# Optimization experiments

Hardware: AMD Instinct MI355X
Metric: run time of the kernel (lower is better)

## Reference

```python
"""Two-layer interleaved hybrid streaming-encoder trunk (chunk-causal, CHUNK = 64).

Layer i uses token mixer (i mod 2): layer 0 = multi-scale retention (RetNet,
chunkwise-recurrent form), layer 1 = Mamba-2 SSD mixer (grouped B/C, causal
depthwise conv, SiLU gate, chunked scan). Every layer is followed by a dense
squared-ReLU MLP. Every sub-layer uses sandwich RMSNorm:
    h = h + RMSNorm_post(sublayer(RMSNorm_pre(h))).

Inputs : x (BATCH, SEQ, D_MODEL) float32 plus per-layer parameters (stacked on a
         leading layer axis per parameter family).
Output : (BATCH, SEQ, D_MODEL).
"""
import math
import jax, jax.numpy as jnp
from jax import lax

D_MODEL = 2048
BATCH = 2
SEQ = 8192
DEPTH = 2

CHUNK = 64
N_MIXERS = 2
N_RET_LAYERS = (DEPTH + 1) // 2
N_SSD_LAYERS = DEPTH // 2
RMS_EPS = 1e-6

RET_HEAD_DK = 256
RET_HEADS = D_MODEL // RET_HEAD_DK
RET_QK = RET_HEADS * RET_HEAD_DK
RET_HEAD_DV = 2 * RET_HEAD_DK
RET_V = RET_HEADS * RET_HEAD_DV
RET_IN = 2 * RET_QK + 2 * RET_V
ROPE_BASE = 10000.0
GN_EPS = 1e-5

SSD_EXPAND = 2
SSD_D_INNER = SSD_EXPAND * D_MODEL
SSD_HEADDIM = 64
SSD_HEADS = SSD_D_INNER // SSD_HEADDIM
SSD_GROUPS = 8
SSD_HEADS_PER_GROUP = SSD_HEADS // SSD_GROUPS
SSD_STATE = 128
SSD_CONV_W = 4
SSD_CONV_DIM = SSD_D_INNER + 2 * SSD_GROUPS * SSD_STATE
SSD_IN = SSD_D_INNER + SSD_CONV_DIM + SSD_HEADS
SSD_NORM_GROUPS = SSD_GROUPS

D_FF = 4 * D_MODEL


def rms_norm(x, w):
    xf = x.astype(jnp.float32)
    y = xf * lax.rsqrt(jnp.mean(xf * xf, axis=-1, keepdims=True) + RMS_EPS)
    return (y * w.astype(jnp.float32)).astype(x.dtype)


def to_chunks(t):
    b, s = t.shape[:2]
    return jnp.moveaxis(t.reshape(b, s // CHUNK, CHUNK, *t.shape[2:]), 1, 0)


def from_chunks(t):
    t = jnp.moveaxis(t, 0, 1)
    return t.reshape(t.shape[0], t.shape[1] * t.shape[2], *t.shape[3:])


def rotary(t, pos):
    half = t.shape[-1] // 2
    inv_freq = ROPE_BASE ** (-jnp.arange(half, dtype=jnp.float32) / half)
    ang = pos.astype(jnp.float32)[:, None] * inv_freq[None, :]
    cos = jnp.cos(ang)[None, :, None, :]
    sin = jnp.sin(ang)[None, :, None, :]
    t1, t2 = t[..., :half], t[..., half:]
    return jnp.concatenate([t1 * cos - t2 * sin, t1 * sin + t2 * cos], axis=-1)


def retention_mixer(u, w_in, gn_w, w_out):
    """Multi-scale retention, chunkwise-recurrent, chunk-causal.
    Within a chunk: decay gamma^|n-m| (whole chunk visible); across chunks the
    standard RetNet recurrence R_i = gamma^B R_{i-1} + K^T (V * zeta)."""
    b, s, _ = u.shape
    f32 = jnp.float32
    proj = u @ w_in
    q, k, v, g = jnp.split(proj, [RET_QK, 2 * RET_QK, 2 * RET_QK + RET_V], axis=-1)
    pos = jnp.arange(s)
    q = rotary(q.astype(f32).reshape(b, s, RET_HEADS, RET_HEAD_DK), pos)
    k = rotary(k.astype(f32).reshape(b, s, RET_HEADS, RET_HEAD_DK), pos) * (RET_HEAD_DK ** -0.5)
    v = v.astype(f32).reshape(b, s, RET_HEADS, RET_HEAD_DV)

    log_gamma = jnp.log1p(-jnp.exp2(-5.0 - jnp.arange(RET_HEADS, dtype=f32)))
    idx = jnp.arange(CHUNK, dtype=f32)
    dist = jnp.abs(idx[:, None] - idx[None, :])
    dmat = jnp.exp(dist[None] * log_gamma[:, None, None])
    xi = jnp.exp((idx[:, None] + 1.0) * log_gamma[None, :])
    zeta = jnp.exp((CHUNK - 1.0 - idx)[:, None] * log_gamma[None, :])
    chunk_decay = jnp.exp(CHUNK * log_gamma)

    def step(state, inp):
        qc, kc, vc = inp
        scores = jnp.einsum('blhd,bmhd->bhlm', qc, kc) * dmat[None]
        inner = jnp.einsum('bhlm,bmhv->blhv', scores, vc)
        cross = jnp.einsum('blhd,bhdv->blhv', qc, state) * xi[None, :, :, None]
        state = state * chunk_decay[None, :, None, None] + jnp.einsum(
            'bmhd,bmhv->bhdv', kc * zeta[None, :, :, None], vc)
        return state, inner + cross

    state0 = jnp.zeros((b, RET_HEADS, RET_HEAD_DK, RET_HEAD_DV), f32)
    _, o = lax.scan(step, state0, (to_chunks(q), to_chunks(k), to_chunks(v)))
    o = from_chunks(o)
    mu = jnp.mean(o, axis=-1, keepdims=True)
    var = jnp.mean(jnp.square(o - mu), axis=-1, keepdims=True)
    o = ((o - mu) * lax.rsqrt(var + GN_EPS)).reshape(b, s, RET_V) * gn_w.astype(f32)
    y = jax.nn.silu(g.astype(f32)) * o
    return y.astype(u.dtype) @ w_out


def causal_depthwise_conv(t, w, bias):
    s = t.shape[1]
    width = w.shape[0]
    tp = jnp.pad(t, ((0, 0), (width - 1, 0), (0, 0)))
    out = bias[None, None, :]
    for tap in range(width):
        out = out + tp[:, tap:tap + s, :] * w[tap][None, None, :]
    return out


def ssd_mixer(u, w_in, conv_w, conv_b, dt_bias, a_log, d_skip, norm_w, w_out):
    """Mamba-2 SSD mixer with grouped B/C, chunked scan over CHUNK-frame chunks."""
    b, s, _ = u.shape
    f32 = jnp.float32
    G, R, P, N = SSD_GROUPS, SSD_HEADS_PER_GROUP, SSD_HEADDIM, SSD_STATE
    proj = u @ w_in
    z, xbc, dt = jnp.split(proj, [SSD_D_INNER, SSD_D_INNER + SSD_CONV_DIM], axis=-1)
    xbc = jax.nn.silu(causal_depthwise_conv(xbc, conv_w, conv_b))
    xs, bm, cm = jnp.split(xbc, [SSD_D_INNER, SSD_D_INNER + G * N], axis=-1)
    xs = xs.astype(f32).reshape(b, s, G, R, P)
    bm = bm.astype(f32).reshape(b, s, G, N)
    cm = cm.astype(f32).reshape(b, s, G, N)
    dt = jax.nn.softplus(dt.astype(f32) + dt_bias.astype(f32)).reshape(b, s, G, R)
    a = -jnp.exp(a_log.astype(f32)).reshape(G, R)
    da = dt * a[None, None]
    xdt = xs * dt[..., None]
    tril = jnp.tril(jnp.ones((CHUNK, CHUNK), dtype=bool))

    def step(state, inp):
        xc, ac, bc, cc = inp
        acum = jnp.cumsum(ac, axis=1)
        seg = acum[:, :, None] - acum[:, None, :]
        lmat = jnp.exp(jnp.where(tril[None, :, :, None, None], seg, -jnp.inf))
        cb = jnp.einsum('blgn,bsgn->blsg', cc, bc)
        y_diag = jnp.einsum('blsgr,bsgrp->blgrp', cb[..., None] * lmat, xc)
        y_off = jnp.einsum('blgn,bgrpn->blgrp', cc, state) * jnp.exp(acum)[..., None]
        decay_to_end = jnp.exp(acum[:, -1:] - acum)
        state = state * jnp.exp(acum[:, -1])[..., None, None] + jnp.einsum(
            'bsgn,bsgrp->bgrpn', bc, xc * decay_to_end[..., None])
        return state, y_diag + y_off

    state0 = jnp.zeros((b, G, R, P, N), f32)
    _, ys = lax.scan(step, state0, (to_chunks(xdt), to_chunks(da), to_chunks(bm), to_chunks(cm)))
    y = from_chunks(ys) + d_skip.astype(f32).reshape(G, R)[None, None, :, :, None] * xs
    y = y.reshape(b, s, SSD_D_INNER) * jax.nn.silu(z.astype(f32))
    yg = y.reshape(b, s, SSD_NORM_GROUPS, SSD_D_INNER // SSD_NORM_GROUPS)
    yg = yg * lax.rsqrt(jnp.mean(yg * yg, axis=-1, keepdims=True) + RMS_EPS)
    y = yg.reshape(b, s, SSD_D_INNER) * norm_w.astype(f32)
    return y.astype(u.dtype) @ w_out


def sq_relu_mlp(u, w_up, w_down):
    h = jax.nn.relu(u @ w_up)
    return (h * h) @ w_down


def setup_inputs(seed: int = 0) -> dict:
    key = jax.random.key(seed)
    ks = jax.random.split(key, 20)
    f32 = jnp.float32

    def nrm(k, shape, scale):
        return jax.random.normal(k, shape, f32) * scale

    def gain(k, shape):
        return 1.0 + 0.05 * jax.random.normal(k, shape, f32)

    x = jax.random.normal(ks[0], (BATCH, SEQ, D_MODEL), f32)
    norm_mix_pre = gain(ks[1], (DEPTH, D_MODEL))
    norm_mix_post = gain(ks[2], (DEPTH, D_MODEL))
    norm_ffn_pre = gain(ks[3], (DEPTH, D_MODEL))
    norm_ffn_post = gain(ks[4], (DEPTH, D_MODEL))

    ret_w_in = nrm(ks[5], (N_RET_LAYERS, D_MODEL, RET_IN), D_MODEL ** -0.5)
    ret_gn_w = gain(ks[6], (N_RET_LAYERS, RET_V))
    ret_w_out = nrm(ks[7], (N_RET_LAYERS, RET_V, D_MODEL), RET_V ** -0.5)

    ssd_w_in = nrm(ks[8], (N_SSD_LAYERS, D_MODEL, SSD_IN), D_MODEL ** -0.5)
    ssd_conv_w = nrm(ks[9], (N_SSD_LAYERS, SSD_CONV_W, SSD_CONV_DIM), SSD_CONV_W ** -0.5)
    ssd_conv_b = nrm(ks[10], (N_SSD_LAYERS, SSD_CONV_DIM), 0.02)
    dt0 = jnp.exp(jax.random.uniform(ks[11], (N_SSD_LAYERS, SSD_HEADS), f32,
                                     math.log(1e-3), math.log(1e-1)))
    ssd_dt_bias = dt0 + jnp.log(-jnp.expm1(-dt0))
    ssd_a_log = jnp.log(jax.random.uniform(ks[12], (N_SSD_LAYERS, SSD_HEADS), f32, 1.0, 16.0))
    ssd_d = gain(ks[13], (N_SSD_LAYERS, SSD_HEADS))
    ssd_norm_w = gain(ks[14], (N_SSD_LAYERS, SSD_D_INNER))
    ssd_w_out = nrm(ks[15], (N_SSD_LAYERS, SSD_D_INNER, D_MODEL), SSD_D_INNER ** -0.5)

    mlp_w_up = nrm(ks[16], (DEPTH, D_MODEL, D_FF), D_MODEL ** -0.5)
    mlp_w_down = nrm(ks[17], (DEPTH, D_FF, D_MODEL), D_FF ** -0.5)

    return {"x": x,
            "norm_mix_pre": norm_mix_pre, "norm_mix_post": norm_mix_post,
            "norm_ffn_pre": norm_ffn_pre, "norm_ffn_post": norm_ffn_post,
            "ret_w_in": ret_w_in, "ret_gn_w": ret_gn_w, "ret_w_out": ret_w_out,
            "ssd_w_in": ssd_w_in, "ssd_conv_w": ssd_conv_w, "ssd_conv_b": ssd_conv_b,
            "ssd_dt_bias": ssd_dt_bias, "ssd_a_log": ssd_a_log, "ssd_d": ssd_d,
            "ssd_norm_w": ssd_norm_w, "ssd_w_out": ssd_w_out,
            "mlp_w_up": mlp_w_up, "mlp_w_down": mlp_w_down}


def reference(x, norm_mix_pre, norm_mix_post, norm_ffn_pre, norm_ffn_post,
              ret_w_in, ret_gn_w, ret_w_out,
              ssd_w_in, ssd_conv_w, ssd_conv_b, ssd_dt_bias, ssd_a_log, ssd_d,
              ssd_norm_w, ssd_w_out, mlp_w_up, mlp_w_down):
    h = x
    for i in range(DEPTH):
        j = i // N_MIXERS
        u = rms_norm(h, norm_mix_pre[i])
        if i % N_MIXERS == 0:
            m = retention_mixer(u, ret_w_in[j], ret_gn_w[j], ret_w_out[j])
        else:
            m = ssd_mixer(u, ssd_w_in[j], ssd_conv_w[j], ssd_conv_b[j], ssd_dt_bias[j],
                          ssd_a_log[j], ssd_d[j], ssd_norm_w[j], ssd_w_out[j])
        h = h + rms_norm(m, norm_mix_post[i])
        u = rms_norm(h, norm_ffn_pre[i])
        h = h + rms_norm(sq_relu_mlp(u, mlp_w_up[i], mlp_w_down[i]), norm_ffn_post[i])
    return h
```

## Files before the change

kernel.hip:

```cpp
#include <hip/hip_runtime.h>
#include <hip/hip_cooperative_groups.h>
#include <cstdio>
namespace cg = cooperative_groups;

#define LAS __attribute__((address_space(3)))
typedef unsigned short bf16_t;
typedef short bf16x8 __attribute__((ext_vector_type(8)));
typedef short s16x4 __attribute__((ext_vector_type(4)));
typedef float f32x4 __attribute__((ext_vector_type(4)));
typedef float f32x2 __attribute__((ext_vector_type(2)));
typedef unsigned u32x4 __attribute__((ext_vector_type(4)));
typedef unsigned u32x2 __attribute__((ext_vector_type(2)));

constexpr int T = 16384, DM = 2048, SEQ = 8192;
constexpr int RIN = 12288;
constexpr int SIN = 10304, SINP = 10496;
constexpr int DFF = 8192;
constexpr int NTHREADS = 512;
constexpr int LDS_STAGE = 131072;
constexpr int LDS_BYTES = LDS_STAGE + 16;

constexpr size_t OFF_WA = 0;
constexpr size_t OFF_WB = 50331648;
constexpr size_t OFF_ACT = OFF_WB + 33554432;
constexpr size_t ACT_BYTES = 402653184;
constexpr size_t HID_BYTES = 268435456;
constexpr size_t OFF_R2 = OFF_ACT + ACT_BYTES;
constexpr size_t R2_BYTES = 134217728;
constexpr size_t OFF_ROT = OFF_R2 + 67108864;
constexpr size_t OFF_HALO = OFF_R2 + 67108864;
constexpr size_t OFF_DTV = OFF_R2 + 67108864 + 16777216;
constexpr size_t OFF_ACV = OFF_DTV + 4194304;
constexpr size_t OFF_CBG = OFF_R2;
constexpr size_t OFF_BAR = OFF_R2 + 100663296;
constexpr size_t WS_END = OFF_R2 + R2_BYTES;

typedef __bf16 bf16x2v __attribute__((ext_vector_type(2)));
__device__ __forceinline__ unsigned cvt_pk_bf16(float lo, float hi) { const f32x2 v = {lo, hi}; const bf16x2v b = __builtin_convertvector(v, bf16x2v); return __builtin_bit_cast(unsigned, b); }
__device__ __forceinline__ unsigned pk2(float lo, float hi) { return cvt_pk_bf16(lo, hi); }
__device__ __forceinline__ unsigned f2bf(float f) { return (unsigned)__builtin_bit_cast(unsigned short, (__bf16)f); }
__device__ __forceinline__ float bflo(unsigned w) { return __uint_as_float(w << 16); }
__device__ __forceinline__ float bfhi(unsigned w) { return __uint_as_float(w & 0xffff0000u); }
__device__ __forceinline__ float bf2f(bf16_t b) { return __uint_as_float(((unsigned)b) << 16); }
__device__ __forceinline__ float wave_sum(float v) {
#pragma unroll
    for (int o = 32; o >= 1; o >>= 1) v += __shfl_xor(v, o);
    return v;
}
__device__ __forceinline__ int otid() { int t = threadIdx.x; asm volatile("" : "+v"(t)); return t; }
#define LDS_BARRIER() do { asm volatile("s_waitcnt lgkmcnt(0)" ::: "memory"); __builtin_amdgcn_s_barrier(); asm volatile("" ::: "memory"); } while (0)
__device__ __forceinline__ float silu(float x) { return x / (1.0f + __expf(-x)); }

__device__ __forceinline__ bf16x8 tr_frag(LAS unsigned char* img, int rs, int kbase, int n0, int lane) {
    const int g = lane >> 4, q = (lane & 15) >> 2, p = lane & 3;
    LAS unsigned char* a0 = img + (kbase + 8 * g + q) * rs + (n0 + 4 * p) * 2;
    s16x4 a = __builtin_amdgcn_ds_read_tr16_b64_v4i16((LAS s16x4*)a0);
    s16x4 b = __builtin_amdgcn_ds_read_tr16_b64_v4i16((LAS s16x4*)(a0 + 4 * rs));
    bf16x8 r = {a[0], a[1], a[2], a[3], b[0], b[1], b[2], b[3]};
    return r;
}

namespace pg8 {
constexpr int BM = 256, BK = 64, HALF = 128, HTB = HALF * BK * 2, STAGE_BYTES = 8 * HTB, NXCD = 8, WGM = 8;
__device__ __forceinline__ int lds_byte(int r, int c) { const int st = (r >> 4) * 2 + (c >> 5), rr = r & 15, cc = c & 31, ob = rr * 64 + cc * 2; return st * 1024 + (ob ^ (((ob >> 9) & 1) << 5)); }
__device__ __forceinline__ void stage_rc(int b, int& R, int& C) { const int st = b / 1024, sb = b % 1024, swz = sb ^ (((sb >> 9) & 1) << 5); R = (st >> 1) * 16 + swz / 64; C = (st & 1) * 32 + (swz % 64) / 2; }
__device__ __forceinline__ int perm32(int rho) { const int n = rho >> 4, i = rho & 15; return 8 * (i >> 2) + 4 * n + (i & 3); }
struct Unit { int pm, pn; };
struct Gemm { const bf16_t* A; const bf16_t* Bt; int M, N, K, lda; int kind; void* out; int ldc; const float* rot; };
struct StaticOrder {
    int nM, nN, nwg, G, c;
    __device__ void init(int M, int N, int G_, int c_) { nM = M / BM; nN = N / BM; nwg = nM * nN; G = G_; c = c_; }
    __device__ bool next(int i, Unit& u) const {
        const long L = (long)i * G + c; if (L >= nwg) return false;
        int wgid = (int)L; { const int q = nwg / NXCD, r = nwg % NXCD, xcd = wgid % NXCD, off = wgid / NXCD; wgid = (xcd < r ? xcd * (q + 1) : r * (q + 1) + (xcd - r) * q) + off; }
        const int nig = WGM * nN, gid = wgid / nig, fm = gid * WGM, gsz = (nM - fm) < WGM ? (nM - fm) : WGM;
        u.pm = fm + ((wgid % nig) % gsz); u.pn = (wgid % nig) / gsz; return true;
    }
};

template <int KIND> __device__ __forceinline__ void epilogue(const Gemm& g, const f32x4 (&acc)[2][2][4][2], const Unit& u, int wr, int wc, int fr, int fq) {
    if constexpr (KIND == 0) {
        float* C = (float*)g.out; const int ldc = g.ldc;
        const int row0 = u.pm * BM + wr * 64 + fr, col0 = u.pn * BM + wc * 32 + 4 * fq;
#pragma unroll
        for (int ai = 0; ai < 2; ++ai)
#pragma unroll
            for (int m = 0; m < 4; ++m) { float* rowp = C + (size_t)(row0 + ai * HALF + m * 16) * ldc + col0;
#pragma unroll
                for (int bj = 0; bj < 2; ++bj)
#pragma unroll
                    for (int n = 0; n < 2; ++n) *(f32x4*)(rowp + bj * HALF + n * 16) = acc[ai][bj][m][n]; }
    } else {
        bf16_t* O = (bf16_t*)g.out; const int ldc = g.ldc;
        const int row0 = u.pm * BM + wr * 64 + fr, col0 = u.pn * BM + wc * 32 + 8 * fq;
        const bool isrot = (KIND == 3) && (u.pn < 16);
        const float sc = (u.pn >= 8) ? 0.0625f : 1.0f;
        constexpr bool relu2 = (KIND == 2);
#pragma unroll
        for (int ai = 0; ai < 2; ++ai)
#pragma unroll
            for (int m = 0; m < 4; ++m) {
                const int row = row0 + ai * HALF + m * 16;
                bf16_t* rowp = O + (size_t)row * ldc + col0;
                const int pos = row & (SEQ - 1);
#pragma unroll
                for (int bj = 0; bj < 2; ++bj) {
                    f32x4 v0 = acc[ai][bj][m][0], v1 = acc[ai][bj][m][1];
                    if (relu2) {
#pragma unroll
                        for (int j = 0; j < 4; ++j) { const float a = fmaxf(v0[j], 0.f), b = fmaxf(v1[j], 0.f); v0[j] = a * a; v1[j] = b * b; }
                    }
                    if (isrot) {
                        const float* rp = g.rot + ((size_t)pos * 128 + 64 * bj + 16 * wc + 4 * fq) * 2;
                        const f32x4 c0 = *(const f32x4*)rp, c1 = *(const f32x4*)(rp + 4);
                        f32x4 r0, r1;
                        r0[0] = v0[0] * c0[0] - v0[1] * c0[1]; r0[1] = v0[0] * c0[1] + v0[1] * c0[0];
                        r0[2] = v0[2] * c0[2] - v0[3] * c0[3]; r0[3] = v0[2] * c0[3] + v0[3] * c0[2];
                        r1[0] = v1[0] * c1[0] - v1[1] * c1[1]; r1[1] = v1[0] * c1[1] + v1[1] * c1[0];
                        r1[2] = v1[2] * c1[2] - v1[3] * c1[3]; r1[3] = v1[2] * c1[3] + v1[3] * c1[2];
                        v0 = r0 * sc; v1 = r1 * sc;
                    }
                    u32x4 w; w.x = cvt_pk_bf16(v0[0], v0[1]); w.y = cvt_pk_bf16(v0[2], v0[3]); w.z = cvt_pk_bf16(v1[0], v1[1]); w.w = cvt_pk_bf16(v1[2], v1[3]);
                    *(u32x4*)(rowp + bj * HALF) = w;
                }
            }
    }
}

template <int KIND> __device__ __forceinline__ void gemm_phase(LAS unsigned char* lds, const Gemm g, const StaticOrder& S) {
    const int tid = otid(), wid = __builtin_amdgcn_readfirstlane(tid >> 6), lane = tid & 63, wr = wid >> 2, wc = wid & 3, fr = lane & 15, fq = lane >> 4;
    const int K = g.K, nt = K / BK, lda = g.lda;
    constexpr bool perm = KIND != 0;
    unsigned voffA[2], voffB[2];
#pragma unroll
    for (int i = 0; i < 2; ++i) { int R, C; stage_rc(tid * 16 + i * 8192, R, C); const int Rb = perm ? ((R & ~31) + perm32(R & 31)) : R;
        voffA[i] = (unsigned)(R * lda + C) * 2u; voffB[i] = (unsigned)(Rb * K + C) * 2u; }
    const size_t kstep = (size_t)(BK * 2);
    const size_t hstepA = (size_t)HALF * lda * 2, hstepB = (size_t)HALF * K * 2;
    const size_t tstepA = 2 * hstepA, tstepB = 2 * hstepB;
    const unsigned ldsw = (unsigned)wid * 1024u;
    const int aoff = lds_byte(wr * 64 + fr, fq * 8), boff = lds_byte(wc * 32 + fr, fq * 8);
#define PG8_SA(b, h) (((b) * 2 + (h)) * HTB)
#define PG8_SB(b, h) ((4 + (b) * 2 + (h)) * HTB)
#define PG8_STAGE(bufoff, gbase, voff) do { _Pragma("unroll") for (int _i = 0; _i < 2; ++_i) \
        __builtin_amdgcn_global_load_lds((const unsigned*)((const char*)(gbase) + (voff)[_i]), (LAS unsigned*)(lds + (bufoff) + ldsw + _i * 8192), 16, 0, 0); } while (0)
#define PG8_LDA(dst, b, h) do { _Pragma("unroll") for (int m = 0; m < 4; ++m) _Pragma("unroll") for (int k = 0; k < 2; ++k) dst[m][k] = *(const LAS bf16x8*)(lds + PG8_SA(b, h) + aoff + m * 2048 + k * 1024); } while (0)
#define PG8_LDB(dst, b, h) do { _Pragma("unroll") for (int n = 0; n < 2; ++n) _Pragma("unroll") for (int k = 0; k < 2; ++k) dst[n][k] = *(const LAS bf16x8*)(lds + PG8_SB(b, h) + boff + n * 2048 + k * 1024); } while (0)
#define PG8_MMA(ai, bj, At, Bt) do { __builtin_amdgcn_s_setprio(1); _Pragma("unroll") for (int m = 0; m < 4; ++m) _Pragma("unroll") for (int n = 0; n < 2; ++n) _Pragma("unroll") for (int k = 0; k < 2; ++k) \
        acc[ai][bj][m][n] = __builtin_amdgcn_mfma_f32_16x16x32_bf16(Bt[n][k], At[m][k], acc[ai][bj][m][n], 0, 0, 0); __builtin_amdgcn_s_setprio(0); } while (0)
#define PG8_WAIT_V(n) asm volatile("s_waitcnt vmcnt(" #n ")" ::: "memory")
#define PG8_WAIT_L(n) asm volatile("s_waitcnt lgkmcnt(" #n ")" ::: "memory")
#define PG8_BAR __builtin_amdgcn_s_barrier()
#define PG8_SCHED __builtin_amdgcn_sched_barrier(0)
    Unit cur, nxt; int ui = 0;
    if (!S.next(0, cur)) return;
    f32x4 acc[2][2][4][2];
#pragma unroll
    for (int a = 0; a < 2; ++a)
#pragma unroll
        for (int b = 0; b < 2; ++b)
#pragma unroll
            for (int m = 0; m < 4; ++m)
#pragma unroll
                for (int n = 0; n < 2; ++n) acc[a][b][m][n] = (f32x4){0.f, 0.f, 0.f, 0.f};
    bf16x8 At[4][2], B0[2][2], B1[2][2];
    const char* cA = (const char*)g.A + (size_t)cur.pm * tstepA; const char* cB = (const char*)g.Bt + (size_t)cur.pn * tstepB;
    PG8_STAGE(PG8_SB(0, 0), cB, voffB); PG8_STAGE(PG8_SA(0, 0), cA, voffA); PG8_STAGE(PG8_SB(0, 1), cB + hstepB, voffB); PG8_STAGE(PG8_SA(0, 1), cA + hstepA, voffA);
    if (wr == 1) PG8_BAR;
    PG8_WAIT_V(4); PG8_BAR;
    PG8_STAGE(PG8_SB(1, 0), cB + kstep, voffB); PG8_STAGE(PG8_SA(1, 0), cA + kstep, voffA); PG8_STAGE(PG8_SB(1, 1), cB + hstepB + kstep, voffB);
    PG8_WAIT_V(6); PG8_BAR;
    for (;;) {
        const bool has_next = S.next(ui + 1, nxt);
        const char* nA = has_next ? (const char*)g.A + (size_t)nxt.pm * tstepA : cA; const char* nB = has_next ? (const char*)g.Bt + (size_t)nxt.pn * tstepB : cB;
        for (int t = 0; t < nt; t += 2) {
            const bool last = (t == nt - 2);
// ... 283 lines not shown
                const bf16x8 ad0 = tr_frag(Ks, QS, ks * 32, (wid * 2 + 0) * 16, lane);
                const bf16x8 ad1 = tr_frag(Ks, QS, ks * 32, (wid * 2 + 1) * 16, lane);
                const bf16x8 bv0 = tr_frag(Vz, VS, ks * 32, 0, lane);
                const bf16x8 bv1 = tr_frag(Vz, VS, ks * 32, 16, lane);
                accS[0][0] = __builtin_amdgcn_mfma_f32_16x16x32_bf16(ad0, bv0, accS[0][0], 0, 0, 0);
                accS[0][1] = __builtin_amdgcn_mfma_f32_16x16x32_bf16(ad0, bv1, accS[0][1], 0, 0, 0);
                accS[1][0] = __builtin_amdgcn_mfma_f32_16x16x32_bf16(ad1, bv0, accS[1][0], 0, 0, 0);
                accS[1][1] = __builtin_amdgcn_mfma_f32_16x16x32_bf16(ad1, bv1, accS[1][1], 0, 0, 0);
            }
#pragma unroll
            for (int a = 0; a < 2; ++a)
#pragma unroll
                for (int cc = 0; cc < 2; ++cc) {
                    u32x2 w; w.x = pk2(accS[a][cc][0], accS[a][cc][1]); w.y = pk2(accS[a][cc][2], accS[a][cc][3]);
                    *(LAS u32x2*)(Stn + (cc * 16 + fr) * QS + ((wid * 2 + a) * 16 + fq * 4) * 2) = w;
                }
            LDS_BARRIER();
          }
        }
#undef RET_LOAD
    }
}

__device__ __forceinline__ void ret_gn(bf16_t* proj, const float* gnw, int wg, int G) {
    const int tid_ = otid(); const int wave = tid_ >> 6, lane = tid_ & 63;
    constexpr int NP = 4;
    for (int pair0 = (wg * 8 + wave) * NP; pair0 < T * 8; pair0 += G * 8 * NP) {
        u32x4 ov[NP], gv[NP];
#pragma unroll
        for (int q = 0; q < NP; ++q) { const int pair = pair0 + q, t = pair >> 3, h = pair & 7;
            const bf16_t* op = proj + (size_t)t * RIN + 4096 + h * 512 + lane * 8; ov[q] = *(const u32x4*)op; gv[q] = *(const u32x4*)(op + 4096); }
#pragma unroll
        for (int q = 0; q < NP; ++q) { const int pair = pair0 + q, t = pair >> 3, h = pair & 7;
            bf16_t* gp = proj + (size_t)t * RIN + 8192 + h * 512 + lane * 8;
            float o[8] = {bflo(ov[q].x), bfhi(ov[q].x), bflo(ov[q].y), bfhi(ov[q].y), bflo(ov[q].z), bfhi(ov[q].z), bflo(ov[q].w), bfhi(ov[q].w)};
            float g[8] = {bflo(gv[q].x), bfhi(gv[q].x), bflo(gv[q].y), bfhi(gv[q].y), bflo(gv[q].z), bfhi(gv[q].z), bflo(gv[q].w), bfhi(gv[q].w)};
            float s = 0.f;
#pragma unroll
            for (int e = 0; e < 8; ++e) s += o[e];
            const float mu = wave_sum(s) * (1.0f / 512.0f);
            float qq = 0.f;
#pragma unroll
            for (int e = 0; e < 8; ++e) { o[e] -= mu; qq += o[e] * o[e]; }
            const float rstd = rsqrtf(wave_sum(qq) * (1.0f / 512.0f) + 1e-5f);
            const f32x4 w0 = *(const f32x4*)(gnw + h * 512 + lane * 8), w1 = *(const f32x4*)(gnw + h * 512 + lane * 8 + 4);
            float y[8];
#pragma unroll
            for (int e = 0; e < 8; ++e) y[e] = silu(g[e]) * (o[e] * rstd) * (e < 4 ? w0[e & 3] : w1[e & 3]);
            u32x4 w; w.x = pk2(y[0], y[1]); w.y = pk2(y[2], y[3]); w.z = pk2(y[4], y[5]); w.w = pk2(y[6], y[7]);
            *(u32x4*)gp = w; }
    }
}

__device__ __forceinline__ void ssd_pre(const bf16_t* proj, bf16_t* halo, float* dtv, float* acv, const float* dt_bias, const float* a_log, int wg, int G) {
    const int tid = otid();
    const int gt = wg * NTHREADS + tid, gs = G * NTHREADS;
    for (int e = gt; e < 256 * 3 * 768; e += gs) {
        const int oc = e % 768, r = (e / 768) % 3, ck = e / (768 * 3);
        const u32x4 v = *(const u32x4*)(proj + (size_t)(ck * 64 + 61 + r) * SINP + 4096 + oc * 8);
        *(u32x4*)(halo + ((size_t)ck * 3 + r) * 6144 + oc * 8) = v;
    }
    const int wave = tid >> 6, lane = tid & 63;
    for (int task = wg * 8 + wave; task < 256 * 64; task += G * 8) {
        const int ck = task >> 6, hd = task & 63;
        const float x = bf2f(proj[(size_t)(ck * 64 + lane) * SINP + 10240 + hd]) + dt_bias[hd];
        const float dt = x > 20.f ? x : log1pf(expf(x));
        float sa = dt * (-expf(a_log[hd]));
#pragma unroll
        for (int o = 1; o < 64; o <<= 1) { const float tt = __shfl_up(sa, o); if (lane >= o) sa += tt; }
        dtv[(size_t)task * 64 + lane] = dt; acv[(size_t)task * 64 + lane] = sa;
    }
}
__device__ __forceinline__ void ssd_cb(bf16_t* proj, const bf16_t* halo, const float* cw, const float* cbias, bf16_t* CBg, LAS unsigned char* lds, int wg, int G) {
    const int tid = otid(), lane = tid & 63, wid = __builtin_amdgcn_readfirstlane(tid >> 6), fr = lane & 15, fq = lane >> 4;
    constexpr int CS = 272;
    LAS unsigned char* Cs = lds; LAS unsigned char* Bs = lds + 17408; LAS unsigned char* RB = lds + 34816; LAS unsigned char* RC = lds + 53248;
    LAS float* Wl = (LAS float*)(lds + 71680);
    const int lm = wid >> 1, c2 = wid & 1;
    u32x4 rc[2], rb[2], rh; f32x4 rw;
    const int hm = tid / 48, hr = (tid % 48) >> 4, hch = tid & 15;
#define CB_LOAD(u_) do { const int g_ = (u_) & 7, bc_ = (u_) >> 3; const bf16_t* bb_ = proj + (size_t)(bc_ * 64) * SINP + 8192 + g_ * 128; \
        _Pragma("unroll") for (int i = 0; i < 2; ++i) { const int idx = i * 512 + tid, row = idx >> 4, ch = idx & 15; rb[i] = *(const u32x4*)(bb_ + (size_t)row * SINP + ch * 8); rc[i] = *(const u32x4*)(bb_ + 1024 + (size_t)row * SINP + ch * 8); } \
        rh = (u32x4){0u, 0u, 0u, 0u}; \
        if (tid < 96 && (bc_ & 127) != 0) rh = *(const u32x4*)(halo + ((size_t)(bc_ - 1) * 3 + hr) * 6144 + 4096 + hm * 1024 + g_ * 128 + hch * 8); \
        if (tid < 320) { const int m_ = tid / 160, q_ = tid % 160, tp_ = q_ >> 5, c4_ = q_ & 31; const int col_ = 4096 + m_ * 1024 + g_ * 128 + c4_ * 4; \
            rw = tp_ < 4 ? *(const f32x4*)(cw + tp_ * 6144 + col_) : *(const f32x4*)(cbias + col_); } } while (0)
    int u = wg;
    if (u < 2048) CB_LOAD(u);
    for (; u < 2048; u += G) {
        const int g = u & 7, t0 = (u >> 3) * 64;
#pragma unroll
        for (int i = 0; i < 2; ++i) { const int idx = i * 512 + tid, row = idx >> 4, ch = idx & 15; *(LAS u32x4*)(RC + (row + 3) * CS + ch * 16) = rc[i]; *(LAS u32x4*)(RB + (row + 3) * CS + ch * 16) = rb[i]; }
        if (tid < 96) *(LAS u32x4*)((hm ? RC : RB) + hr * CS + hch * 16) = rh;
        if (tid < 320) { const int m_ = tid / 160, q_ = tid % 160; *(LAS f32x4*)(Wl + m_ * 640 + (q_ >> 5) * 128 + (q_ & 31) * 4) = rw; }
        LDS_BARRIER();
        const int un = u + G;
        if (un < 2048) CB_LOAD(un);
#pragma unroll
        for (int mtx = 0; mtx < 2; ++mtx) {
            LAS unsigned char* R = mtx ? RC : RB; LAS unsigned char* O = mtx ? Cs : Bs;
            const LAS float* wl = Wl + mtx * 640;
#pragma unroll
            for (int i = 0; i < 2; ++i) {
                const int idx = i * 512 + tid, row = idx >> 4, ch = idx & 15;
                float acc8[8];
                { const f32x4 b0 = *(const LAS f32x4*)(wl + 512 + ch * 8), b1 = *(const LAS f32x4*)(wl + 512 + ch * 8 + 4);
#pragma unroll
                  for (int e = 0; e < 4; ++e) { acc8[e] = b0[e]; acc8[4 + e] = b1[e]; } }
#pragma unroll
                for (int tp = 0; tp < 4; ++tp) {
                    const u32x4 xv = *(const LAS u32x4*)(R + (row + tp) * CS + ch * 16);
                    const f32x4 w0 = *(const LAS f32x4*)(wl + tp * 128 + ch * 8), w1 = *(const LAS f32x4*)(wl + tp * 128 + ch * 8 + 4);
                    acc8[0] += w0[0] * bflo(xv.x); acc8[1] += w0[1] * bfhi(xv.x); acc8[2] += w0[2] * bflo(xv.y); acc8[3] += w0[3] * bfhi(xv.y);
                    acc8[4] += w1[0] * bflo(xv.z); acc8[5] += w1[1] * bfhi(xv.z); acc8[6] += w1[2] * bflo(xv.w); acc8[7] += w1[3] * bfhi(xv.w);
                }
                u32x4 o; o.x = pk2(silu(acc8[0]), silu(acc8[1])); o.y = pk2(silu(acc8[2]), silu(acc8[3])); o.z = pk2(silu(acc8[4]), silu(acc8[5])); o.w = pk2(silu(acc8[6]), silu(acc8[7]));
                *(LAS u32x4*)(O + row * CS + ch * 16) = o;
                *(u32x4*)(proj + (size_t)(t0 + row) * SINP + 8192 + mtx * 1024 + g * 128 + ch * 8) = o;
            }
        }
        LDS_BARRIER();
        f32x4 aW0 = {0.f, 0.f, 0.f, 0.f}, aW1 = {0.f, 0.f, 0.f, 0.f};
#pragma unroll
        for (int ks = 0; ks < 4; ++ks) {
            const bf16x8 a = *(const LAS bf16x8*)(Cs + (lm * 16 + fr) * CS + ks * 64 + fq * 16);
// ... 22 lines not shown
        const int grp = unit & 7, ii = unit >> 3, b = ii >> 4, hd = grp * 8 + ((ii & 15) >> 1), ph = ii & 1;
        const float dsk = d_skip[hd];
        f32x4 accT[2];
        accT[0] = (f32x4){0.f, 0.f, 0.f, 0.f}; accT[1] = (f32x4){0.f, 0.f, 0.f, 0.f};
        for (int i = tid; i < 8704 / 4; i += NTHREADS) ((LAS unsigned*)Sts0)[i] = 0u;
        const bf16_t* base = proj + (size_t)(b * SEQ) * SINP;
        const bf16_t* bb = base + 8192 + grp * 128;
        const bf16_t* cbp = base + 9216 + grp * 128;
        bf16_t* xb = (bf16_t*)base + 4096 + hd * 64 + ph * 32;
        const bf16_t* zb = base + hd * 64 + ph * 32;
        const int xrow = (tid & 255) >> 2, xch = tid & 3;
        const int wrow = tid >> 3, ws0 = (tid & 7) * 8;
        if (tid < 40) { const int tp = tid >> 3, c4 = tid & 7; const int col = hd * 64 + ph * 32 + c4 * 4; *(LAS f32x4*)(Wx + tp * 32 + c4 * 4) = tp < 4 ? *(const f32x4*)(cw + tp * 6144 + col) : *(const f32x4*)(cbias + col); }
        const bf16_t* hxb = halo + (size_t)(b * 128) * 3 * 6144 + hd * 64 + ph * 32 + xch * 8;
        const bf16_t* cgp = CBg + ((size_t)(b * SEQ + wrow) * 8 + grp) * 64 + ws0;
        const float* dtp = dtv + ((size_t)(b * 128) * 64 + hd) * 64;
        const float* acp = acv + ((size_t)(b * 128) * 64 + hd) * 64;
        u32x4 rc[2][2], rb[2][2], rxz[2], rcb[2], rxh[2][3]; f32x4 rds[2][2], ras[2][2]; float ral[2], rax[2], rdx[2], rat[2], ra0[2] = {0.f, 0.f};
#define SSD_PREFETCH(S_, cc_) do { const size_t ro_ = (size_t)(cc_) * 64 * SINP; \
            _Pragma("unroll") for (int i = 0; i < 2; ++i) { const int idx = i * 512 + tid, row = idx >> 4, ch = idx & 15; rc[S_][i] = *(const u32x4*)(cbp + ro_ + (size_t)row * SINP + ch * 8); rb[S_][i] = *(const u32x4*)(bb + ro_ + (size_t)row * SINP + ch * 8); } \
            rxz[S_] = *(const u32x4*)((tid < 256 ? (const bf16_t*)xb : zb) + ro_ + (size_t)xrow * SINP + xch * 8); \
            if (tid < 256) { _Pragma("unroll") for (int k_ = 1; k_ <= 3; ++k_) { const int r_ = xrow - k_; \
                rxh[S_][k_ - 1] = r_ >= 0 ? *(const u32x4*)(xb + ro_ + (size_t)r_ * SINP + xch * 8) : ((cc_) > 0 ? *(const u32x4*)(hxb + ((size_t)((cc_) - 1) * 3 + (3 + r_)) * 6144) : (u32x4){0u, 0u, 0u, 0u}); } } \
            rcb[S_] = *(const u32x4*)(cgp + (size_t)(cc_) * 64 * 512); \
            const float* d_ = dtp + (size_t)(cc_) * 4096; const float* a_ = acp + (size_t)(cc_) * 4096; \
            rds[S_][0] = *(const f32x4*)(d_ + ws0); rds[S_][1] = *(const f32x4*)(d_ + ws0 + 4); ras[S_][0] = *(const f32x4*)(a_ + ws0); ras[S_][1] = *(const f32x4*)(a_ + ws0 + 4); \
            ral[S_] = a_[wrow]; rax[S_] = a_[xrow]; rdx[S_] = d_[xrow]; rat[S_] = a_[63]; if (tid < 64) ra0[S_] = a_[tid]; } while (0)
        LDS_BARRIER();
        SSD_PREFETCH(0, 0);
        for (int c0 = 0; c0 < 128; c0 += 2) {
#pragma unroll
          for (int par = 0; par < 2; ++par) {
            const int c = c0 + par;
            LAS unsigned char* Stc = Sts0 + par * 8704; LAS unsigned char* Stn = Sts0 + (par ^ 1) * 8704;
#pragma unroll
            for (int i = 0; i < 2; ++i) { const int idx = i * 512 + tid, row = idx >> 4, ch = idx & 15; *(LAS u32x4*)(Cs + row * CS + ch * 16) = rc[0][i]; *(LAS u32x4*)(Bs + row * CS + ch * 16) = rb[0][i]; }
            if (tid >= 256) *(LAS u32x4*)(Zs + xrow * XS + xch * 16) = rxz[0];
            else {
                float xc[8];
                { const f32x4 b0 = *(const LAS f32x4*)(Wx + 128 + xch * 8), b1 = *(const LAS f32x4*)(Wx + 128 + xch * 8 + 4);
#pragma unroll
                  for (int e = 0; e < 4; ++e) { xc[e] = b0[e]; xc[4 + e] = b1[e]; } }
#pragma unroll
                for (int tp = 0; tp < 4; ++tp) {
                    const u32x4 xv = tp == 3 ? rxz[0] : rxh[0][2 - tp];
                    const f32x4 w0 = *(const LAS f32x4*)(Wx + tp * 32 + xch * 8), w1 = *(const LAS f32x4*)(Wx + tp * 32 + xch * 8 + 4);
                    xc[0] += w0[0] * bflo(xv.x); xc[1] += w0[1] * bfhi(xv.x); xc[2] += w0[2] * bflo(xv.y); xc[3] += w0[3] * bfhi(xv.y);
                    xc[4] += w1[0] * bflo(xv.z); xc[5] += w1[1] * bfhi(xv.z); xc[6] += w1[2] * bflo(xv.w); xc[7] += w1[3] * bfhi(xv.w);
                }
#pragma unroll
                for (int e = 0; e < 8; ++e) xc[e] = silu(xc[e]);
                u32x4 xo; xo.x = pk2(xc[0], xc[1]); xo.y = pk2(xc[2], xc[3]); xo.z = pk2(xc[4], xc[5]); xo.w = pk2(xc[6], xc[7]);
                *(LAS u32x4*)(Xs + xrow * XS + xch * 16) = xo;
                const float f = rdx[0] * expf(rat[0] - rax[0]);
                u32x4 z; z.x = pk2(bflo(xo.x) * f, bfhi(xo.x) * f); z.y = pk2(bflo(xo.y) * f, bfhi(xo.y) * f); z.z = pk2(bflo(xo.z) * f, bfhi(xo.z) * f); z.w = pk2(bflo(xo.w) * f, bfhi(xo.w) * f);
                *(LAS u32x4*)(Xw + xrow * XS + xch * 16) = z;
            }
            {
                const u32x4 rcv = rcb[0];
                const float cv[8] = {bflo(rcv.x), bfhi(rcv.x), bflo(rcv.y), bfhi(rcv.y), bflo(rcv.z), bfhi(rcv.z), bflo(rcv.w), bfhi(rcv.w)};
                float wv[8];
#pragma unroll
                for (int e = 0; e < 8; ++e) { const float as = e < 4 ? ras[0][0][e & 3] : ras[0][1][e & 3], ds = e < 4 ? rds[0][0][e & 3] : rds[0][1][e & 3];
                    wv[e] = (wrow >= ws0 + e) ? cv[e] * expf(ral[0] - as) * ds : 0.f; }
                u32x4 w; w.x = pk2(wv[0], wv[1]); w.y = pk2(wv[2], wv[3]); w.z = pk2(wv[4], wv[5]); w.w = pk2(wv[6], wv[7]);
                *(LAS u32x4*)(Ws + wrow * WS + ws0 * 2) = w;
            }
            if (tid < 64) acum[tid] = ra0[0];
            LDS_BARRIER();
            if (c + 1 < 128) SSD_PREFETCH(0, c + 1);
            const float atot = acum[63];
            float al[4];
#pragma unroll
            for (int j = 0; j < 4; ++j) al[j] = acum[lm * 16 + fq * 4 + j];
            f32x4 aY0 = {0.f, 0.f, 0.f, 0.f}, aY1 = {0.f, 0.f, 0.f, 0.f}, aD = {0.f, 0.f, 0.f, 0.f};
#pragma unroll
            for (int ks = 0; ks < 4; ks += 2) {
                const bf16x8 a0 = *(const LAS bf16x8*)(Cs + (lm * 16 + fr) * CS + ks * 64 + fq * 16);
                const bf16x8 s0 = *(const LAS bf16x8*)(Stc + (c2 * 16 + fr) * CS + ks * 64 + fq * 16);
                const bf16x8 a1 = *(const LAS bf16x8*)(Cs + (lm * 16 + fr) * CS + (ks + 1) * 64 + fq * 16);
                const bf16x8 s1 = *(const LAS bf16x8*)(Stc + (c2 * 16 + fr) * CS + (ks + 1) * 64 + fq * 16);
                aY0 = __builtin_amdgcn_mfma_f32_16x16x32_bf16(a0, s0, aY0, 0, 0, 0);
                aY1 = __builtin_amdgcn_mfma_f32_16x16x32_bf16(a1, s1, aY1, 0, 0, 0);
            }
#pragma unroll
            for (int ks = 0; ks < 2; ++ks) {
                const bf16x8 a = *(const LAS bf16x8*)(Ws + (lm * 16 + fr) * WS + ks * 64 + fq * 16);
                const bf16x8 bx = tr_frag(Xs, XS, ks * 32, c2 * 16, lane);
                aD = __builtin_amdgcn_mfma_f32_16x16x32_bf16(a, bx, aD, 0, 0, 0);
            }
            {
                const int pc = c2 * 16 + fr;
                bf16_t* ob = xb + (size_t)(c * 64) * SINP + pc;
#pragma unroll
                for (int j = 0; j < 4; ++j) { const int l = lm * 16 + fq * 4 + j;
                    const float xv = bf2f(*(const LAS bf16_t*)(Xs + l * XS + pc * 2)), zv = bf2f(*(const LAS bf16_t*)(Zs + l * XS + pc * 2));
                    const float y = aD[j] + (aY0[j] + aY1[j]) * expf(al[j]) + dsk * xv;
                    ob[(size_t)l * SINP] = (bf16_t)f2bf(y * silu(zv)); }
            }
            const float sdec = expf(atot);
            accT[0] *= sdec; accT[1] *= sdec;
#pragma unroll
            for (int ks = 0; ks < 2; ++ks) {
                const bf16x8 an_ = tr_frag(Bs, CS, ks * 32, wid * 16, lane);
                const bf16x8 bp0 = tr_frag(Xw, XS, ks * 32, 0, lane);
                const bf16x8 bp1 = tr_frag(Xw, XS, ks * 32, 16, lane);
                accT[0] = __builtin_amdgcn_mfma_f32_16x16x32_bf16(an_, bp0, accT[0], 0, 0, 0);
                accT[1] = __builtin_amdgcn_mfma_f32_16x16x32_bf16(an_, bp1, accT[1], 0, 0, 0);
            }
#pragma unroll
            for (int pi = 0; pi < 2; ++pi) {
                u32x2 w; w.x = pk2(accT[pi][0], accT[pi][1]); w.y = pk2(accT[pi][2], accT[pi][3]);
                *(LAS u32x2*)(Stn + (pi * 16 + fr) * CS + (wid * 16 + fq * 4) * 2) = w;
            }
            LDS_BARRIER();
          }
        }
#undef SSD_PREFETCH
    }
}

__device__ __forceinline__ void ssd_norm(bf16_t* proj, const float* nw, int wg, int G) {
    const int tid_ = otid(); const int wave = tid_ >> 6, lane = tid_ & 63;
    constexpr int NP = 4;
    for (int pair0 = (wg * 8 + wave) * NP; pair0 < T * 8; pair0 += G * 8 * NP) {
        u32x4 yv[NP];
#pragma unroll
        for (int q = 0; q < NP; ++q) { const int pair = pair0 + q, t = pair >> 3, gr = pair & 7; yv[q] = *(const u32x4*)(proj + (size_t)t * SINP + 4096 + gr * 512 + lane * 8); }
#pragma unroll
        for (int q = 0; q < NP; ++q) { const int pair = pair0 + q, t = pair >> 3, gr = pair & 7;
            bf16_t* yp = proj + (size_t)t * SINP + 4096 + gr * 512 + lane * 8;
            float y[8] = {bflo(yv[q].x), bfhi(yv[q].x), bflo(yv[q].y), bfhi(yv[q].y), bflo(yv[q].z), bfhi(yv[q].z), bflo(yv[q].w), bfhi(yv[q].w)};
            float qq = 0.f;
#pragma unroll
            for (int e = 0; e < 8; ++e) qq += y[e] * y[e];
            const float r = rsqrtf(wave_sum(qq) * (1.0f / 512.0f) + 1e-6f);
            const f32x4 w0 = *(const f32x4*)(nw + gr * 512 + lane * 8), w1 = *(const f32x4*)(nw + gr * 512 + lane * 8 + 4);
            u32x4 w; w.x = pk2(y[0] * r * w0[0], y[1] * r * w0[1]); w.y = pk2(y[2] * r * w0[2], y[3] * r * w0[3]);
            w.z = pk2(y[4] * r * w1[0], y[5] * r * w1[1]); w.w = pk2(y[6] * r * w1[2], y[7] * r * w1[3]);
            *(u32x4*)yp = w; }
    }
}

#define XB_TMO      128
#define XB_XCNT(j)  (256  + 64 * (j))
#define XB_XSUB(j)  (1280 + 64 * (j))
#define XB_XGEN(j)  (2304 + 64 * (j))
#define XB_TOP      3328
#define XB_TOPGEN   3392
#define XCD_BAR_WORDS 3456
#define XB_SPIN_CAP (1u << 18)
__device__ __forceinline__ unsigned xb_ld(unsigned* p)              { return __hip_atomic_load(p, __ATOMIC_RELAXED, __HIP_MEMORY_SCOPE_AGENT); }
__device__ __forceinline__ unsigned xb_add(unsigned* p, unsigned v) { return __hip_atomic_fetch_add(p, v, __ATOMIC_RELAXED, __HIP_MEMORY_SCOPE_AGENT); }
// ... 41 lines not shown
            asm volatile("s_waitcnt vmcnt(0)" ::: "memory");
        } else {
            XB_SPIN(xb_ld(&bar[XB_XGEN(b.x)]) == gen, bar);
            __builtin_amdgcn_fence(__ATOMIC_ACQUIRE, "agent");
            asm volatile("s_waitcnt vmcnt(0)" ::: "memory");
        }
    }
    __syncthreads();
}

struct Params {
    const float* x; const float* nmp; const float* nmq; const float* nfp; const float* nfq;
    const float* ret_w_in; const float* ret_gn_w; const float* ret_w_out;
    const float* ssd_w_in; const float* conv_w; const float* conv_b; const float* dt_bias; const float* a_log; const float* d_skip; const float* ssd_norm_w; const float* ssd_w_out;
    const float* w_up; const float* w_down;
    float* out; unsigned char* ws;
};


__global__ void __launch_bounds__(NTHREADS, 2) mega(Params p) {
    extern __shared__ __attribute__((aligned(16))) unsigned char lds_raw[];
    LAS unsigned char* lds = (LAS unsigned char*)lds_raw;
    cg::grid_group grid = cg::this_grid();
    const int G = gridDim.x, wg = blockIdx.x;
    bf16_t* WA = (bf16_t*)(p.ws + OFF_WA); bf16_t* WB = (bf16_t*)(p.ws + OFF_WB);
    bf16_t* ACT = (bf16_t*)(p.ws + OFF_ACT); bf16_t* U_ACT = (bf16_t*)(p.ws + OFF_ACT + HID_BYTES); bf16_t* F_ACT = (bf16_t*)(p.ws + OFF_ACT + HID_BYTES);
    bf16_t* U_R2 = (bf16_t*)(p.ws + OFF_R2); bf16_t* MF_R2 = (bf16_t*)(p.ws + OFF_R2);
    float* ROT = (float*)(p.ws + OFF_ROT); bf16_t* HALO = (bf16_t*)(p.ws + OFF_HALO); float* DTV = (float*)(p.ws + OFF_DTV); float* ACV = (float*)(p.ws + OFF_ACV); bf16_t* CBG = (bf16_t*)(p.ws + OFF_CBG); bf16_t* PG = (bf16_t*)p.out; bf16_t* HB1 = (bf16_t*)p.out; bf16_t* HB2 = (bf16_t*)(p.ws + OFF_ACT + HID_BYTES + 67108864);

#define GEMM(KIND, ...) do { const pg8::Gemm gd = pg8::Gemm{__VA_ARGS__}; pg8::StaticOrder S; S.init(gd.M, gd.N, G, wg); pg8::gemm_phase<KIND>(lds, gd, S); GSYNC(); } while (0)
    unsigned* barw = (unsigned*)(p.ws + OFF_BAR);
    volatile LAS unsigned* bst = (volatile LAS unsigned*)(lds + LDS_STAGE);
    if (wg == 0) for (int i = threadIdx.x; i < XCD_BAR_WORDS; i += NTHREADS) barw[i] = 0u;
    if (threadIdx.x < 2) bst[threadIdx.x] = 0u;
    norm_pass(NormDesc{0, p.x, nullptr, nullptr, nullptr, p.nmp, U_R2, 0, 0}, wg, G);
    convert_w(ConvDesc{p.ret_w_in, WA, 2048, RIN, RIN, 1}, lds, wg, G);
    convert_w(ConvDesc{p.ret_w_out, WB, 4096, 2048, 2048, 0}, lds, wg, G);
    rot_table(ROT, wg, G);
    grid.sync();
    const XcdBarrier xb = xcd_barrier_post(barw, bst);
#define GSYNC() xcd_barrier(xb)
    GEMM(3, U_R2, WA, T, RIN, 2048, 2048, 3, ACT, RIN, ROT);
    ret_pre(ACT, PG, lds, wg, G); GSYNC();
    ret_scan(ACT, PG, lds, wg, G); GSYNC();
    ret_gn(ACT, p.ret_gn_w, wg, G); GSYNC();
    GEMM(1, ACT + 8192, WB, T, 2048, 4096, RIN, 1, MF_R2, 2048, nullptr);
    norm_pass(NormDesc{1, MF_R2, p.x, HB1, p.nmq, p.nfp, U_ACT, 0, 1}, wg, G);
    convert_w(ConvDesc{p.w_up, WA, 2048, DFF, DFF, 0}, lds, wg, G);
    convert_w(ConvDesc{p.w_down, WB, DFF, 2048, 2048, 0}, lds, wg, G);
    GSYNC();
    GEMM(2, U_ACT, WA, T, DFF, 2048, 2048, 2, ACT, DFF, nullptr);
    GEMM(1, ACT, WB, T, 2048, DFF, DFF, 1, F_ACT, 2048, nullptr);
    norm_pass(NormDesc{1, F_ACT, HB1, HB1, p.nfq, p.nmp + DM, U_R2, 1, 1}, wg, G);
    convert_w(ConvDesc{p.ssd_w_in, WA, 2048, SIN, SINP, 0}, lds, wg, G);
    convert_w(ConvDesc{p.ssd_w_out, WB, 4096, 2048, 2048, 0}, lds, wg, G);
    GSYNC();
    GEMM(1, U_R2, WA, T, SINP, 2048, 2048, 1, ACT, SINP, nullptr);
    ssd_pre(ACT, HALO, DTV, ACV, p.dt_bias, p.a_log, wg, G); GSYNC();
    ssd_cb(ACT, HALO, p.conv_w, p.conv_b, CBG, lds, wg, G); GSYNC();
    ssd_scan(ACT, HALO, p.conv_w, p.conv_b, CBG, DTV, ACV, p.d_skip, lds, wg, G); GSYNC();
    ssd_norm(ACT, p.ssd_norm_w, wg, G); GSYNC();
    GEMM(1, ACT + 4096, WB, T, 2048, 4096, SINP, 1, MF_R2, 2048, nullptr);
    norm_pass(NormDesc{1, MF_R2, HB1, HB2, p.nmq + DM, p.nfp + DM, U_ACT, 1, 1}, wg, G);
    convert_w(ConvDesc{p.w_up + (size_t)2048 * DFF, WA, 2048, DFF, DFF, 0}, lds, wg, G);
    convert_w(ConvDesc{p.w_down + (size_t)DFF * 2048, WB, DFF, 2048, 2048, 0}, lds, wg, G);
    GSYNC();
    GEMM(2, U_ACT, WA, T, DFF, 2048, 2048, 2, ACT, DFF, nullptr);
    GEMM(1, ACT, WB, T, 2048, DFF, DFF, 1, F_ACT, 2048, nullptr);
    norm_pass(NormDesc{2, F_ACT, HB2, p.out, p.nfq + DM, nullptr, nullptr, 1, 0}, wg, G);
#undef GEMM
#undef GSYNC
}

extern "C" void kernel_launch(void* const* d_in, const int* in_sizes, int n_in, void* d_out, int out_size, void* d_ws, size_t ws_size, hipStream_t stream) {
    static int grid_blocks = 0;
    if (!grid_blocks) {
        int dev = 0, cus = 0, per_cu = 0;
        hipGetDevice(&dev);
        hipDeviceGetAttribute(&cus, hipDeviceAttributeMultiprocessorCount, dev);
        hipFuncSetAttribute((const void*)mega, hipFuncAttributeMaxDynamicSharedMemorySize, LDS_BYTES);
        hipOccupancyMaxActiveBlocksPerMultiprocessor(&per_cu, (const void*)mega, NTHREADS, LDS_BYTES);
        if (per_cu < 1) per_cu = 1;
        grid_blocks = cus * per_cu;
        if (ws_size < WS_END) { fprintf(stderr, "kernel_launch: workspace too small: %zu < %zu\n", ws_size, (size_t)WS_END); grid_blocks = -1; }
    }
    if (grid_blocks < 0) return;
    Params p{};
    p.x = (const float*)d_in[0]; p.nmp = (const float*)d_in[1]; p.nmq = (const float*)d_in[2]; p.nfp = (const float*)d_in[3]; p.nfq = (const float*)d_in[4];
    p.ret_w_in = (const float*)d_in[5]; p.ret_gn_w = (const float*)d_in[6]; p.ret_w_out = (const float*)d_in[7];
    p.ssd_w_in = (const float*)d_in[8]; p.conv_w = (const float*)d_in[9]; p.conv_b = (const float*)d_in[10]; p.dt_bias = (const float*)d_in[11];
    p.a_log = (const float*)d_in[12]; p.d_skip = (const float*)d_in[13]; p.ssd_norm_w = (const float*)d_in[14]; p.ssd_w_out = (const float*)d_in[15];
    p.w_up = (const float*)d_in[16]; p.w_down = (const float*)d_in[17];
    p.out = (float*)d_out; p.ws = (unsigned char*)d_ws;
    void* args[] = {&p};
    hipError_t e = hipLaunchCooperativeKernel((const void*)mega, dim3(grid_blocks), dim3(NTHREADS), args, LDS_BYTES, stream);
    if (e != hipSuccess) fprintf(stderr, "cooperative launch failed: %s (grid %d)\n", hipGetErrorString(e), grid_blocks);
}
```

Before: 5.001 ms.

## Fuse SSD halo copy into in-proj GEMM epilogue and compute dt via separate mini-GEMM

The SSD input-projection GEMM now covers only the first 10240 columns, and a new epilogue kind writes the conv halo rows straight from the accumulators. The dt columns are computed by a dedicated small MFMA GEMM per chunk that also does softplus and the cumulative decay scan. This removes the separate ssd_pre pass and one grid barrier. The padded weight width is reduced and CBG is moved to avoid overlap. The change also swaps expf/division for fast __expf/rcp intrinsics in the SSD scan and SiLU, which slightly reduces accuracy.

```diff
diff --git a/kernel.hip b/kernel.hip
--- a/kernel.hip
+++ b/kernel.hip
@@ -14,7 +14,7 @@
 
 constexpr int T = 16384, DM = 2048, SEQ = 8192;
 constexpr int RIN = 12288;
-constexpr int SIN = 10304, SINP = 10496;
+constexpr int SIN = 10304, SINP = 10496, SINW = 10368, SING = 10240;
 constexpr int DFF = 8192;
 constexpr int NTHREADS = 512;
 constexpr int LDS_STAGE = 131072;
@@ -31,7 +31,7 @@
 constexpr size_t OFF_HALO = OFF_R2 + 67108864;
 constexpr size_t OFF_DTV = OFF_R2 + 67108864 + 16777216;
 constexpr size_t OFF_ACV = OFF_DTV + 4194304;
-constexpr size_t OFF_CBG = OFF_R2;
+constexpr size_t OFF_CBG = OFF_R2 + 109051904;
 constexpr size_t OFF_BAR = OFF_R2 + 100663296;
 constexpr size_t WS_END = OFF_R2 + R2_BYTES;
 
@@ -49,7 +49,7 @@
 }
 __device__ __forceinline__ int otid() { int t = threadIdx.x; asm volatile("" : "+v"(t)); return t; }
 #define LDS_BARRIER() do { asm volatile("s_waitcnt lgkmcnt(0)" ::: "memory"); __builtin_amdgcn_s_barrier(); asm volatile("" ::: "memory"); } while (0)
-__device__ __forceinline__ float silu(float x) { return x / (1.0f + __expf(-x)); }
+__device__ __forceinline__ float silu(float x) { return x * __builtin_amdgcn_rcpf(1.0f + __expf(-x)); }
 
 __device__ __forceinline__ bf16x8 tr_frag(LAS unsigned char* img, int rs, int kbase, int n0, int lane) {
     const int g = lane >> 4, q = (lane & 15) >> 2, p = lane & 3;
@@ -122,6 +122,9 @@
                     }
                     u32x4 w; w.x = cvt_pk_bf16(v0[0], v0[1]); w.y = cvt_pk_bf16(v0[2], v0[3]); w.z = cvt_pk_bf16(v1[0], v1[1]); w.w = cvt_pk_bf16(v1[2], v1[3]);
                     *(u32x4*)(rowp + bj * HALF) = w;
+                    if constexpr (KIND == 5) {
+                        if (m == 3 && fr >= 13 && u.pn >= 16) *(u32x4*)((bf16_t*)g.rot + ((size_t)(row >> 6) * 3 + (fr - 13)) * 6144 + (col0 - 4096) + bj * HALF) = w;
+                    }
                 }
             }
     }
@@ -511,25 +514,58 @@
     }
 }
 
-__device__ __forceinline__ void ssd_pre(const bf16_t* proj, bf16_t* halo, float* dtv, float* acv, const float* dt_bias, const float* a_log, int wg, int G) {
-    const int tid = otid();
-    const int gt = wg * NTHREADS + tid, gs = G * NTHREADS;
-    for (int e = gt; e < 256 * 3 * 768; e += gs) {
-        const int oc = e % 768, r = (e / 768) % 3, ck = e / (768 * 3);
-        const u32x4 v = *(const u32x4*)(proj + (size_t)(ck * 64 + 61 + r) * SINP + 4096 + oc * 8);
-        *(u32x4*)(halo + ((size_t)ck * 3 + r) * 6144 + oc * 8) = v;
-    }
-    const int wave = tid >> 6, lane = tid & 63;
-    for (int task = wg * 8 + wave; task < 256 * 64; task += G * 8) {
-        const int ck = task >> 6, hd = task & 63;
-        const float x = bf2f(proj[(size_t)(ck * 64 + lane) * SINP + 10240 + hd]) + dt_bias[hd];
-        const float dt = x > 20.f ? x : log1pf(expf(x));
-        float sa = dt * (-expf(a_log[hd]));
-#pragma unroll
-        for (int o = 1; o < 64; o <<= 1) { const float tt = __shfl_up(sa, o); if (lane >= o) sa += tt; }
-        dtv[(size_t)task * 64 + lane] = dt; acv[(size_t)task * 64 + lane] = sa;
-    }
-}
+__device__ __forceinline__ void ssd_dt(const bf16_t* U, const bf16_t* Wdt, const float* dt_bias, const float* a_log, float* dtv, float* acv, LAS unsigned char* lds, int wg, int G) {
+    const int tid = otid(), lane = tid & 63, wid = __builtin_amdgcn_readfirstlane(tid >> 6), fr = lane & 15, fq = lane >> 4;
+    constexpr int QS = 528;
+    LAS unsigned char* As = lds; LAS unsigned char* Bs = lds + 33792;
+    LAS float* dtl = (LAS float*)(lds + 67584);
+    const int lm = wid >> 1, c2 = wid & 1;
+    for (int ck = wg; ck < 256; ck += G) {
+        const bf16_t* ab = U + (size_t)(ck * 64) * DM;
+        u32x4 ra[4], rb[4];
+#define DT_LOAD(sl_) do { _Pragma("unroll") for (int i = 0; i < 4; ++i) { const int idx = i * 512 + tid, row = idx >> 5, ch = idx & 31; \
+            ra[i] = *(const u32x4*)(ab + (size_t)row * DM + (sl_) * 256 + ch * 8); rb[i] = *(const u32x4*)(Wdt + (size_t)row * DM + (sl_) * 256 + ch * 8); } } while (0)
+        DT_LOAD(0);
+        f32x4 a0 = {0.f, 0.f, 0.f, 0.f}, a1 = {0.f, 0.f, 0.f, 0.f};
+        for (int sl = 0; sl < 8; ++sl) {
+#pragma unroll
+            for (int i = 0; i < 4; ++i) { const int idx = i * 512 + tid, row = idx >> 5, ch = idx & 31; *(LAS u32x4*)(As + row * QS + ch * 16) = ra[i]; *(LAS u32x4*)(Bs + row * QS + ch * 16) = rb[i]; }
+            LDS_BARRIER();
+            if (sl + 1 < 8) DT_LOAD(sl + 1);
+#pragma unroll
+            for (int ks = 0; ks < 8; ++ks) {
+                const bf16x8 a = *(const LAS bf16x8*)(As + (lm * 16 + fr) * QS + ks * 64 + fq * 16);
+                const bf16x8 b0 = *(const LAS bf16x8*)(Bs + ((c2 * 2 + 0) * 16 + fr) * QS + ks * 64 + fq * 16);
+                const bf16x8 b1 = *(const LAS bf16x8*)(Bs + ((c2 * 2 + 1) * 16 + fr) * QS + ks * 64 + fq * 16);
+                a0 = __builtin_amdgcn_mfma_f32_16x16x32_bf16(a, b0, a0, 0, 0, 0);
+                a1 = __builtin_amdgcn_mfma_f32_16x16x32_bf16(a, b1, a1, 0, 0, 0);
+            }
+            LDS_BARRIER();
+        }
+#undef DT_LOAD
+        {
+            const int h0 = (c2 * 2 + 0) * 16 + fr, h1 = h0 + 16;
+            const float b0 = dt_bias[h0], b1 = dt_bias[h1];
+            f32x4 d0, d1;
+#pragma unroll
+            for (int j = 0; j < 4; ++j) { const float x0 = a0[j] + b0, x1 = a1[j] + b1; d0[j] = x0 > 20.f ? x0 : log1pf(expf(x0)); d1[j] = x1 > 20.f ? x1 : log1pf(expf(x1)); }
+            *(LAS f32x4*)(dtl + h0 * 64 + lm * 16 + fq * 4) = d0;
+            *(LAS f32x4*)(dtl + h1 * 64 + lm * 16 + fq * 4) = d1;
+        }
+        LDS_BARRIER();
+#pragma unroll
+        for (int hh = 0; hh < 8; ++hh) {
+            const int hd = wid * 8 + hh;
+            const float dt = dtl[hd * 64 + lane];
+            float sa = dt * (-expf(a_log[hd]));
+#pragma unroll
+            for (int o = 1; o < 64; o <<= 1) { const float tt = __shfl_up(sa, o); if (lane >= o) sa += tt; }
+            dtv[((size_t)ck * 64 + hd) * 64 + lane] = dt; acv[((size_t)ck * 64 + hd) * 64 + lane] = sa;
+        }
+        LDS_BARRIER();
+    }
+}
+
 __device__ __forceinline__ void ssd_cb(bf16_t* proj, const bf16_t* halo, const float* cw, const float* cbias, bf16_t* CBg, LAS unsigned char* lds, int wg, int G) {
     const int tid = otid(), lane = tid & 63, wid = __builtin_amdgcn_readfirstlane(tid >> 6), fr = lane & 15, fq = lane >> 4;
     constexpr int CS = 272;
@@ -658,7 +694,7 @@
                 for (int e = 0; e < 8; ++e) xc[e] = silu(xc[e]);
                 u32x4 xo; xo.x = pk2(xc[0], xc[1]); xo.y = pk2(xc[2], xc[3]); xo.z = pk2(xc[4], xc[5]); xo.w = pk2(xc[6], xc[7]);
                 *(LAS u32x4*)(Xs + xrow * XS + xch * 16) = xo;
-                const float f = rdx[0] * expf(rat[0] - rax[0]);
+                const float f = rdx[0] * __expf(rat[0] - rax[0]);
                 u32x4 z; z.x = pk2(bflo(xo.x) * f, bfhi(xo.x) * f); z.y = pk2(bflo(xo.y) * f, bfhi(xo.y) * f); z.z = pk2(bflo(xo.z) * f, bfhi(xo.z) * f); z.w = pk2(bflo(xo.w) * f, bfhi(xo.w) * f);
                 *(LAS u32x4*)(Xw + xrow * XS + xch * 16) = z;
             }
@@ -668,7 +704,7 @@
                 float wv[8];
 #pragma unroll
                 for (int e = 0; e < 8; ++e) { const float as = e < 4 ? ras[0][0][e & 3] : ras[0][1][e & 3], ds = e < 4 ? rds[0][0][e & 3] : rds[0][1][e & 3];
-                    wv[e] = (wrow >= ws0 + e) ? cv[e] * expf(ral[0] - as) * ds : 0.f; }
+                    wv[e] = (wrow >= ws0 + e) ? cv[e] * __expf(ral[0] - as) * ds : 0.f; }
                 u32x4 w; w.x = pk2(wv[0], wv[1]); w.y = pk2(wv[2], wv[3]); w.z = pk2(wv[4], wv[5]); w.w = pk2(wv[6], wv[7]);
                 *(LAS u32x4*)(Ws + wrow * WS + ws0 * 2) = w;
             }
@@ -701,10 +737,10 @@
 #pragma unroll
                 for (int j = 0; j < 4; ++j) { const int l = lm * 16 + fq * 4 + j;
                     const float xv = bf2f(*(const LAS bf16_t*)(Xs + l * XS + pc * 2)), zv = bf2f(*(const LAS bf16_t*)(Zs + l * XS + pc * 2));
-                    const float y = aD[j] + (aY0[j] + aY1[j]) * expf(al[j]) + dsk * xv;
+                    const float y = aD[j] + (aY0[j] + aY1[j]) * __expf(al[j]) + dsk * xv;
                     ob[(size_t)l * SINP] = (bf16_t)f2bf(y * silu(zv)); }
             }
-            const float sdec = expf(atot);
+            const float sdec = __expf(atot);
             accT[0] *= sdec; accT[1] *= sdec;
 #pragma unroll
             for (int ks = 0; ks < 2; ++ks) {
@@ -852,11 +888,11 @@
     GEMM(2, U_ACT, WA, T, DFF, 2048, 2048, 2, ACT, DFF, nullptr);
     GEMM(1, ACT, WB, T, 2048, DFF, DFF, 1, F_ACT, 2048, nullptr);
     norm_pass(NormDesc{1, F_ACT, HB1, HB1, p.nfq, p.nmp + DM, U_R2, 1, 1}, wg, G);
-    convert_w(ConvDesc{p.ssd_w_in, WA, 2048, SIN, SINP, 0}, lds, wg, G);
+    convert_w(ConvDesc{p.ssd_w_in, WA, 2048, SIN, SINW, 0}, lds, wg, G);
     convert_w(ConvDesc{p.ssd_w_out, WB, 4096, 2048, 2048, 0}, lds, wg, G);
     GSYNC();
-    GEMM(1, U_R2, WA, T, SINP, 2048, 2048, 1, ACT, SINP, nullptr);
-    ssd_pre(ACT, HALO, DTV, ACV, p.dt_bias, p.a_log, wg, G); GSYNC();
+    GEMM(5, U_R2, WA, T, SING, 2048, 2048, 5, ACT, SINP, (const float*)HALO);
+    ssd_dt(U_R2, WA + (size_t)SING * 2048, p.dt_bias, p.a_log, DTV, ACV, lds, wg, G);
     ssd_cb(ACT, HALO, p.conv_w, p.conv_b, CBG, lds, wg, G); GSYNC();
     ssd_scan(ACT, HALO, p.conv_w, p.conv_b, CBG, DTV, ACV, p.d_skip, lds, wg, G); GSYNC();
     ssd_norm(ACT, p.ssd_norm_w, wg, G); GSYNC();
```

Result: faster. 4.883 ms (median of 2 runs) (-2.4%).
